# Optimization experiments

Measured on AMD Instinct MI355X. Metric: run time of the kernel, lower is better.

The kernel has to match this reference:

```python
import jax, jax.numpy as jnp
from jax import lax
import numpy as np

D_MODEL = 1024
BATCH = 8
SEQ = 8192
DEPTH = 2

CTX_LEN = 256
GRID_W = 64
HEAD_DIM = 64
A_Q_HEADS = 6
A_KV_HEADS = 2
F_GROUPS = 4
F_GROUP_CH = 64
C_Q_HEADS = 6
C_KV_HEADS = 2
WINDOW = 128
Q_BLOCK = 128
ROPE_THETA = 10000.0
AXIS_ROT = HEAD_DIM // 2
D_FF = -(-8 * D_MODEL // (3 * 256)) * 256
NORM_EPS = 1e-6
NEG_INF = -1e30

Q_A_W = A_Q_HEADS * HEAD_DIM
KV_A_W = A_KV_HEADS * HEAD_DIM
F_W = F_GROUPS * F_GROUP_CH
Q_C_W = C_Q_HEADS * HEAD_DIM
KV_C_W = C_KV_HEADS * HEAD_DIM
IN_WIDTH = Q_A_W + 2 * KV_A_W + F_W + Q_C_W + 2 * KV_C_W
MIX_WIDTH = Q_A_W + F_W + Q_C_W


def rms_norm(x, g):
    xf = x.astype(jnp.float32)
    y = xf * lax.rsqrt(jnp.mean(xf * xf, axis=-1, keepdims=True) + NORM_EPS)
    return (y * g.astype(jnp.float32)).astype(x.dtype)


def adaln(cond, w_ada, b_ada):
    m = jax.nn.silu(cond) @ w_ada + b_ada
    return jnp.split(m, 6, axis=-1)


def axial_rope_tables(n_tokens):
    rows = n_tokens // GRID_W
    row = jnp.repeat(jnp.arange(rows, dtype=jnp.float32), GRID_W)
    col = jnp.tile(jnp.arange(GRID_W, dtype=jnp.float32), rows)
    inv_freq = ROPE_THETA ** (-jnp.arange(0, AXIS_ROT, 2, dtype=jnp.float32) / AXIS_ROT)
    ang = jnp.concatenate([row[:, None] * inv_freq, col[:, None] * inv_freq], axis=-1)
    return jnp.cos(ang), jnp.sin(ang)


def apply_rope(x, cos, sin):
    xf = x.astype(jnp.float32)
    half = HEAD_DIM // 2
    x1, x2 = xf[..., :half], xf[..., half:]
    c = cos[None, :, None, :]
    s = sin[None, :, None, :]
    return jnp.concatenate([x1 * c - x2 * s, x2 * c + x1 * s], axis=-1).astype(x.dtype)


def gqa_logits(q, k):
    b, lq, h, dh = q.shape
    kvh = k.shape[2]
    qg = q.reshape(b, lq, kvh, h // kvh, dh)
    return jnp.einsum('bqhgd,bkhd->bhgqk', qg, k, preferred_element_type=jnp.float32) * (dh ** -0.5)


def gqa_combine(p, v):
    o = jnp.einsum('bhgqk,bkhd->bqhgd', p.astype(v.dtype), v)
    return o.reshape(o.shape[0], o.shape[1], -1)


def sink_logits(sink, like):
    kvh, g = like.shape[1], like.shape[2]
    return jnp.broadcast_to(sink.astype(jnp.float32).reshape(1, kvh, g, 1, 1), like.shape[:-1] + (1,))


def dense_attention(q, k, v, sink=None):
    s = gqa_logits(q, k)
    if sink is None:
        return gqa_combine(jax.nn.softmax(s, axis=-1), v)
    s = jnp.concatenate([s, sink_logits(sink, s)], axis=-1)
    p = jax.nn.softmax(s, axis=-1)[..., :-1]
    return gqa_combine(p, v)


def global_attention(q, k, v, k_ctx, v_ctx):
    b, s, h, dh = q.shape
    nb = s // Q_BLOCK
    k_all = jnp.concatenate([k_ctx, k], axis=1)
    v_all = jnp.concatenate([v_ctx, v], axis=1)
    qb = jnp.moveaxis(q.reshape(b, nb, Q_BLOCK, h, dh), 1, 0)
    ob = lax.map(lambda qi: dense_attention(qi, k_all, v_all), qb)
    return jnp.moveaxis(ob, 0, 1).reshape(b, s, h * dh)


def window_attention(q, k, v, k_ctx, v_ctx, sink):
    b, s, h, dh = q.shape
    nb = s // Q_BLOCK
    band = Q_BLOCK + 2 * WINDOW
    n_ctx = k_ctx.shape[1]
    pad = ((0, 0), (WINDOW, WINDOW), (0, 0), (0, 0))
    kp = jnp.pad(k, pad)
    vp = jnp.pad(v, pad)
    qb = jnp.moveaxis(q.reshape(b, nb, Q_BLOCK, h, dh), 1, 0)
    qi_idx = jnp.arange(Q_BLOCK)[:, None]
    kj = jnp.arange(band)[None, :]
    in_window = jnp.abs(kj - WINDOW - qi_idx) <= WINDOW

    def one_block(args):
        qi, n = args
        start = n * Q_BLOCK
        kb = lax.dynamic_slice_in_dim(kp, start, band, axis=1)
        vb = lax.dynamic_slice_in_dim(vp, start, band, axis=1)
        kpos = start - WINDOW + kj
        valid = in_window & (kpos >= 0) & (kpos < s)
        s_loc = jnp.where(valid, gqa_logits(qi, kb), NEG_INF)
        s_ctx = gqa_logits(qi, k_ctx)
        logits = jnp.concatenate([s_loc, s_ctx, sink_logits(sink, s_loc)], axis=-1)
        p = jax.nn.softmax(logits, axis=-1)
        return gqa_combine(p[..., :band], vb) + gqa_combine(p[..., band:band + n_ctx], v_ctx)

    ob = lax.map(one_block, (qb, jnp.arange(nb)))
    return jnp.moveaxis(ob, 0, 1).reshape(b, s, h * dh)


def fourier_mix(u):
    b, l, _ = u.shape
    ug = u.astype(jnp.float32).reshape(b, l, F_GROUPS, F_GROUP_CH)
    f = jnp.fft.fftn(ug, axes=(1, 3), norm='ortho').real
    return f.reshape(b, l, F_W).astype(u.dtype)


def mixer_inputs(h, w_in, q_norm, k_norm, rope):
    b, l, _ = h.shape
    widths = (Q_A_W, KV_A_W, KV_A_W, F_W, Q_C_W, KV_C_W, KV_C_W)
    points = [int(p) for p in np.cumsum(widths)[:-1]]
    qa, ka, va, fb, qc, kc, vc = jnp.split(h @ w_in, points, axis=-1)
    qa = rms_norm(qa.reshape(b, l, A_Q_HEADS, HEAD_DIM), q_norm)
    ka = rms_norm(ka.reshape(b, l, A_KV_HEADS, HEAD_DIM), k_norm)
    va = va.reshape(b, l, A_KV_HEADS, HEAD_DIM)
    qc = qc.reshape(b, l, C_Q_HEADS, HEAD_DIM)
    kc = kc.reshape(b, l, C_KV_HEADS, HEAD_DIM)
    vc = vc.reshape(b, l, C_KV_HEADS, HEAD_DIM)
    if rope is not None:
        cos, sin = rope
        qa, ka = apply_rope(qa, cos, sin), apply_rope(ka, cos, sin)
        qc, kc = apply_rope(qc, cos, sin), apply_rope(kc, cos, sin)
    return qa, ka, va, fb, qc, kc, vc


def swiglu(h, w_gate, w_up, w_down):
    return (jax.nn.silu(h @ w_gate) * (h @ w_up)) @ w_down


def setup_inputs(seed: int = 0) -> dict:
    key = jax.random.key(seed)
    ks = jax.random.split(key, 18)
    n = jax.random.normal
    f32 = jnp.float32
    return {
        'x': n(ks[0], (BATCH, SEQ, D_MODEL), f32),
        'c': n(ks[1], (BATCH, D_MODEL), f32),
        'ctx': n(ks[2], (BATCH, CTX_LEN, D_MODEL), f32),
        'c_ctx': n(ks[3], (D_MODEL,), f32),
        'w_ada': 0.02 * n(ks[4], (DEPTH, D_MODEL, 6 * D_MODEL), f32),
        'b_ada': 0.01 * n(ks[5], (DEPTH, 6 * D_MODEL), f32),
        'g_mix': 1.0 + 0.05 * n(ks[6], (DEPTH, D_MODEL), f32),
        'g_ffn': 1.0 + 0.05 * n(ks[7], (DEPTH, D_MODEL), f32),
        'w_in': n(ks[8], (DEPTH, D_MODEL, IN_WIDTH), f32) * D_MODEL ** -0.5,
        'q_norm': 1.0 + 0.05 * n(ks[9], (DEPTH, HEAD_DIM), f32),
        'k_norm': 1.0 + 0.05 * n(ks[10], (DEPTH, HEAD_DIM), f32),
        'sink': 0.5 * n(ks[11], (DEPTH, C_Q_HEADS), f32),
        'w_out': n(ks[12], (DEPTH, MIX_WIDTH, D_MODEL), f32) * MIX_WIDTH ** -0.5,
        'w_gate': n(ks[13], (DEPTH, D_MODEL, D_FF), f32) * D_MODEL ** -0.5,
        'w_up': n(ks[14], (DEPTH, D_MODEL, D_FF), f32) * D_MODEL ** -0.5,
        'w_down': n(ks[15], (DEPTH, D_FF, D_MODEL), f32) * D_FF ** -0.5,
        'g_final': 1.0 + 0.05 * n(ks[16], (D_MODEL,), f32),
    }


def reference(x, c, ctx, c_ctx, w_ada, b_ada, g_mix, g_ffn, w_in, q_norm, k_norm, sink, w_out, w_gate, w_up, w_down, g_final):
    rope = axial_rope_tables(x.shape[1])
    for l in range(DEPTH):
        update_ctx = l < DEPTH - 1
        sh1, sc1, gt1, sh2, sc2, gt2 = [m[:, None, :] for m in adaln(c, w_ada[l], b_ada[l])]
        csh1, csc1, cgt1, csh2, csc2, cgt2 = adaln(c_ctx, w_ada[l], b_ada[l])
        h = rms_norm(x, g_mix[l]) * (1 + sc1) + sh1
        hc = rms_norm(ctx, g_mix[l]) * (1 + csc1) + csh1
        qa, ka, va, fb, qc, kc, vc = mixer_inputs(h, w_in[l], q_norm[l], k_norm[l], rope)
        qac, kac, vac, fbc, qcc, kcc, vcc = mixer_inputs(hc, w_in[l], q_norm[l], k_norm[l], None)
        o = jnp.concatenate([
            global_attention(qa, ka, va, kac, vac),
            fourier_mix(fb),
            window_attention(qc, kc, vc, kcc, vcc, sink[l]),
        ], axis=-1)
        x = x + gt1 * (o @ w_out[l])
        x = x + gt2 * swiglu(rms_norm(x, g_ffn[l]) * (1 + sc2) + sh2, w_gate[l], w_up[l], w_down[l])
        if update_ctx:
            oc = jnp.concatenate([
                dense_attention(qac, kac, vac),
                fourier_mix(fbc),
                dense_attention(qcc, kcc, vcc, sink[l]),
            ], axis=-1)
            ctx = ctx + cgt1 * (oc @ w_out[l])
            ctx = ctx + cgt2 * swiglu(rms_norm(ctx, g_ffn[l]) * (1 + csc2) + csh2, w_gate[l], w_up[l], w_down[l])
    return rms_norm(x, g_final)
```

## Files before the change

kernel.hip:

```cpp
#include <hip/hip_runtime.h>
#include <hip/hip_cooperative_groups.h>
#include <cstdio>
#include <cstdint>
#include <hip/hip_bf16.h>
#include <cmath>
namespace pg8 {
#define PG8_LAS __attribute__((address_space(3)))
typedef unsigned short bf16_t;
typedef short bf16x8 __attribute__((ext_vector_type(8)));
typedef float f32x4 __attribute__((ext_vector_type(4)));
typedef unsigned u32x4 __attribute__((ext_vector_type(4)));
constexpr int BM = 256, BK = 64, HALF = 128, HTB = HALF * BK * 2  , STAGE_BYTES = 8 * HTB, NXCD = 8, WGM = 4;

__host__ __device__ __forceinline__ int lds_byte(int r, int c) { const int st = (r >> 4) * 2 + (c >> 5), rr = r & 15, cc = c & 31, ob = rr * 64 + cc * 2; return st * 1024 + (ob ^ (((ob >> 9) & 1) << 5)); }
__host__ __device__ __forceinline__ void stage_rc(int b, int& R, int& C) { const int st = b / 1024, sb = b % 1024, swz = sb ^ (((sb >> 9) & 1) << 5); R = (st >> 1) * 16 + swz / 64; C = (st & 1) * 32 + (swz % 64) / 2; }
__host__ __device__ __forceinline__ int perm32(int rho) { const int n = rho >> 4, i = rho & 15; return 8 * (i >> 2) + 4 * n + (i & 3); }

struct Unit { int pm, pn; };
struct Gemm { const bf16_t* A; const bf16_t* Bt; int M, N, K; };

struct StaticOrder {
    int nM, nN, nwg, G, c;
    __host__ __device__ void init(int M, int N, int G_, int c_) { nM = M / BM; nN = N / BM; nwg = nM * nN; G = G_; c = c_; }
    __host__ __device__ bool next(int i, Unit& u) const {
        const long L = (long)i * G + c; if (L >= nwg) return false;
        int wgid = (int)L; { const int q = nwg / NXCD, r = nwg % NXCD, xcd = wgid % NXCD, off = wgid / NXCD; wgid = (xcd < r ? xcd * (q + 1) : r * (q + 1) + (xcd - r) * q) + off; }
        const int nig = WGM * nN, gid = wgid / nig, fm = gid * WGM, gsz = (nM - fm) < WGM ? (nM - fm) : WGM;
        u.pm = fm + ((wgid % nig) % gsz); u.pn = (wgid % nig) / gsz; return true;
    }
    __device__ __forceinline__ void a_ready(const Unit&) const {}
    __device__ __forceinline__ void done(const Unit&) const {}
};

__device__ __forceinline__ unsigned cvt_pk_bf16(float lo, float hi) { unsigned r; asm volatile("v_cvt_pk_bf16_f32 %0, %1, %2" : "=v"(r) : "v"(lo), "v"(hi)); return r; }
typedef float f32x2 __attribute__((ext_vector_type(2)));
template <int XM> __device__ __forceinline__ float lane_xor_add(float v) {
    if constexpr (XM == 32) { const auto rr = __builtin_amdgcn_permlane32_swap(__float_as_uint(v), __float_as_uint(v), false, false); return __uint_as_float(rr[0]) + __uint_as_float(rr[1]); }
    else return v + __uint_as_float((unsigned)__builtin_amdgcn_ds_swizzle((int)__float_as_uint(v), (XM << 10) | 0x1f));
}
typedef unsigned u32x4 __attribute__((ext_vector_type(4)));
constexpr float QK_C2 = 0.125f * 1.4426950408889634f;
constexpr int BR_TILES = 33;

struct RowOrder {
    StaticOrder s; int mode, nn;
    __host__ __device__ void init(int N, int G_, int c_, int mode_) { mode = mode_; nn = N / BM; s.init(mode_ == 1 ? 65536 : 67584, N, G_, c_); }
    __host__ __device__ bool next(int i, Unit& u) const {
        if (mode == 2) { if (i != 0 || s.c >= 8 * nn) return false; u.pm = (s.c / nn) * 33; u.pn = s.c % nn; return true; }
        if (!s.next(i, u)) return false; if (mode == 1) u.pm = u.pm + (u.pm >> 5) + 1; return true; }
    __device__ __forceinline__ void a_ready(const Unit&) const {}
    __device__ __forceinline__ void done(const Unit&) const {}
};

struct EpiInProj {
    static constexpr bool PERM = true, AFTER_DRAIN = false;
    bf16_t* P; bf16_t* UT; bf16_t* UTc; const float* qn; const float* kn;
    __device__ __forceinline__ void operator()(const f32x4 (&acc)[2][2][4][2], const Unit& u, int wr, int wc, int fr, int fq) const {
        const int b = u.pm / BR_TILES, pt = u.pm % BR_TILES; const bool is_ctx = (pt == 0);
        const int slot = u.pn * 4 + wc;
        const int rloc = wr * 64 + fr;
        if (slot >= 20) {
            const int which = (slot - 20) >> 2, g = (slot - 20) & 3, qi = fr & 3; const bool r1 = (fr & 1) != 0, h1 = (fr & 2) != 0;
            const unsigned selB = r1 ? 0x03020706u : 0x05040100u;
            bf16_t* base; size_t pitch;
            if (is_ctx) { base = UTc + (size_t)(b * 256 + g * 64) * 512 + which * 256 + (rloc - qi); pitch = 512; }
            else { base = UT + (size_t)(b * 256 + g * 64) * 16384 + which * 8192 + (pt - 1) * 256 + (rloc - qi); pitch = 16384; }
            typedef unsigned u32x2 __attribute__((ext_vector_type(2)));
#pragma unroll
            for (int ai = 0; ai < 2; ++ai)
#pragma unroll
                for (int m = 0; m < 4; ++m)
#pragma unroll
                    for (int bj = 0; bj < 2; ++bj)
#pragma unroll
                        for (int n = 0; n < 2; ++n) { const f32x4 v = acc[ai][bj][m][n]; const unsigned w0 = cvt_pk_bf16(v[0], v[1]), w1 = cvt_pk_bf16(v[2], v[3]);
                            const unsigned snd = h1 ? w0 : w1, rcv = (unsigned)__builtin_amdgcn_update_dpp(0, (int)snd, 0x4E, 0xF, 0xF, true);
                            const unsigned a0 = h1 ? rcv : w0, a1 = h1 ? w1 : rcv;
                            const unsigned p0 = (unsigned)__builtin_amdgcn_update_dpp(0, (int)a0, 0xB1, 0xF, 0xF, true), p1 = (unsigned)__builtin_amdgcn_update_dpp(0, (int)a1, 0xB1, 0xF, 0xF, true);
                            u32x2 x; x.x = __builtin_amdgcn_perm(p0, a0, selB); x.y = __builtin_amdgcn_perm(p1, a1, selB);
                            *(u32x2*)(base + (size_t)(32 * bj + 8 * fq + 4 * n + qi) * pitch + ai * 128 + m * 16) = x; }
            return;
        }
        const bool isq = slot < 6 || (slot >= 10 && slot < 16);
        const bool isk = slot == 6 || slot == 7 || slot == 16 || slot == 17;
        const bool donorm = slot < 8;
        const bool dorope = (isq || isk) && !is_ctx;
        const float* gam = slot < 6 ? qn : kn;
        f32x4 gv[2][2];
#pragma unroll
        for (int bj = 0; bj < 2; ++bj)
#pragma unroll
            for (int n = 0; n < 2; ++n) gv[bj][n] = donorm ? *(const f32x4*)(gam + 32 * bj + 8 * fq + 4 * n) : (f32x4){1.f, 1.f, 1.f, 1.f};
        const float qs = isq ? QK_C2 : 1.f;
        bf16_t* orow0 = P + (size_t)(u.pm * 256 + rloc) * 1280 + slot * 64 + 8 * fq;
        float rf[2][4];
#pragma unroll
        for (int n = 0; n < 2; ++n)
#pragma unroll
            for (int j = 0; j < 4; ++j) rf[n][j] = __builtin_amdgcn_exp2f(-(float)((8 * fq + 4 * n + j) & 15) * (13.287712379549449f / 16.0f)) * 0.15915494309189535f;
        const int tl0 = (pt - 1) * 256 + rloc;
#pragma unroll
        for (int ai = 0; ai < 2; ++ai)
#pragma unroll
            for (int m = 0; m < 4; ++m) {
                f32x4 v[2][2];
#pragma unroll
                for (int bj = 0; bj < 2; ++bj)
#pragma unroll
                    for (int n = 0; n < 2; ++n) v[bj][n] = acc[ai][bj][m][n];
                if (donorm) {
                    float ss = 0.f;
#pragma unroll
                    for (int bj = 0; bj < 2; ++bj)
#pragma unroll
                        for (int n = 0; n < 2; ++n) ss += (v[bj][n][0] * v[bj][n][0] + v[bj][n][1] * v[bj][n][1]) + (v[bj][n][2] * v[bj][n][2] + v[bj][n][3] * v[bj][n][3]);
                    ss = lane_xor_add<16>(ss); ss = lane_xor_add<32>(ss);
                    const float rs = 1.0f / sqrtf(ss * (1.0f / 64.0f) + 1e-6f);
#pragma unroll
                    for (int bj = 0; bj < 2; ++bj)
#pragma unroll
                        for (int n = 0; n < 2; ++n) v[bj][n] = v[bj][n] * rs * gv[bj][n];
                }
                if (dorope) {
                    const int tl = tl0 + ai * 128 + m * 16; const float fp = (float)(fq >= 2 ? (tl & 63) : (tl >> 6));
#pragma unroll
                    for (int n = 0; n < 2; ++n) {
                        f32x4 cc, sn;
#pragma unroll
                        for (int j = 0; j < 4; ++j) { const float rev = __builtin_amdgcn_fractf(fp * rf[n][j]); cc[j] = __builtin_amdgcn_cosf(rev); sn[j] = __builtin_amdgcn_sinf(rev); }
                        const f32x4 x1 = v[0][n], x2 = v[1][n];
                        v[0][n] = x1 * cc - x2 * sn; v[1][n] = x2 * cc + x1 * sn;
                    }
                }
#pragma unroll
                for (int bj = 0; bj < 2; ++bj) {
                    const f32x4 v0 = v[bj][0] * qs, v1 = v[bj][1] * qs;
                    u32x4 w; w.x = cvt_pk_bf16(v0[0], v0[1]); w.y = cvt_pk_bf16(v0[2], v0[3]); w.z = cvt_pk_bf16(v1[0], v1[1]); w.w = cvt_pk_bf16(v1[2], v1[3]);
                    *(u32x4*)(orow0 + (size_t)(ai * 128 + m * 16) * 1280 + 32 * bj) = w;
                }
            }
    }
};

struct EpiFourier {
    static constexpr bool PERM = true, AFTER_DRAIN = false;
    bf16_t* O; int mode; float scale;
    __device__ __forceinline__ void operator()(const f32x4 (&acc)[2][2][4][2], const Unit& u, int wr, int wc, int fr, int fq) const {
        const size_t row0 = mode ? (size_t)(u.pn >> 5) * 8448 + 256 + (u.pn & 31) : (size_t)u.pn * 8448; const int rstride = mode ? 32 : 1;
        bf16_t* base = O + row0 * 1024 + 384 + wc * 32 + 8 * fq;
// ... 420 lines not shown
  #undef RESC
  #undef ROT
}
constexpr int ATTN_LDS_BYTES=LDS_BYTES;
#undef SBAR
#undef WAIT_BAR
}
namespace cg = cooperative_groups;
#define LAS __attribute__((address_space(3)))
typedef unsigned short u16;
typedef unsigned v4u __attribute__((ext_vector_type(4)));
typedef float f32x4 __attribute__((ext_vector_type(4)));
#define LDS_WAIT() asm volatile("s_waitcnt lgkmcnt(0)" ::: "memory")
#define XB_TMO      128
#define XB_XCNT(j)  (256  + 64 * (j))
#define XB_XSUB(j)  (1280 + 64 * (j))
#define XB_XGEN(j)  (2304 + 64 * (j))
#define XB_TOP      3328
#define XB_TOPGEN   3392
#define XCD_BAR_WORDS 3456
#define XB_SPIN_CAP (1u << 18)

__device__ __forceinline__ unsigned xb_ld(unsigned* p)              { return __hip_atomic_load(p, __ATOMIC_RELAXED, __HIP_MEMORY_SCOPE_AGENT); }
__device__ __forceinline__ unsigned xb_add(unsigned* p, unsigned v) { return __hip_atomic_fetch_add(p, v, __ATOMIC_RELAXED, __HIP_MEMORY_SCOPE_AGENT); }
__device__ __forceinline__ unsigned xb_xcc_id() { return (unsigned)__builtin_amdgcn_s_getreg((3 << 11) | 20) & 0xFu; }
#define XB_SPIN(cond, bar) do { unsigned _sp = 0; while (cond) { __builtin_amdgcn_s_sleep(1); \
    if ((++_sp & 255u) == 0u) { if (xb_ld(&(bar)[XB_TMO])) break; if (_sp > XB_SPIN_CAP) { atomicAdd(&(bar)[XB_TMO], 1u); break; } } } } while (0)

struct XcdBarrier {
    unsigned* bar; unsigned x;
    volatile LAS unsigned* st;
};

__device__ __forceinline__ XcdBarrier xcd_barrier_post(unsigned* bar, volatile LAS unsigned* st) {
    XcdBarrier b; b.bar = bar; b.x = xb_xcc_id(); b.st = st;
    if (threadIdx.x == 0) (void)xb_add(&bar[XB_XCNT(b.x)], 1u);
    return b;
}
__device__ __forceinline__ void xcd_barrier_complete(unsigned* bar, unsigned x, unsigned& nloc, unsigned& nx) {
    const unsigned G = gridDim.x * gridDim.y * gridDim.z;
    unsigned sum, cnt, mine, sp = 0u;
    for (;;) {
        sum = 0u; cnt = 0u; mine = 0u;
#pragma unroll
        for (unsigned j = 0; j < 16; ++j) { const unsigned c = xb_ld(&bar[XB_XCNT(j)]); sum += c; cnt += (c > 0u) ? 1u : 0u; mine = (j == x) ? c : mine; }
        if (sum == G) break;
        __builtin_amdgcn_s_sleep(1);
        if ((++sp & 255u) == 0u) { if (xb_ld(&bar[XB_TMO])) break; if (sp > XB_SPIN_CAP) { atomicAdd(&bar[XB_TMO], 1u); break; } }
    }
    nloc = mine > 0u ? mine : 1u; nx = cnt > 0u ? cnt : 1u;
}

__device__ __forceinline__ void xcd_barrier(const XcdBarrier& b) {
    asm volatile("s_waitcnt vmcnt(0)" ::: "memory");
    __syncthreads();
    if (threadIdx.x == 0) {
        unsigned* bar = b.bar;
        __builtin_amdgcn_s_waitcnt(0);
        unsigned nloc = b.st[0], nx = b.st[1];
        if (nloc == 0u) { xcd_barrier_complete(bar, b.x, nloc, nx); b.st[0] = nloc; b.st[1] = nx; }
        const unsigned old = xb_add(&bar[XB_XSUB(b.x)], 1u);
        const unsigned gen = old / nloc;
        if (old + 1u == (gen + 1u) * nloc) {
            __builtin_amdgcn_fence(__ATOMIC_RELEASE, "agent");
            asm volatile("s_waitcnt vmcnt(0)" ::: "memory");
            const unsigned og = xb_add(&bar[XB_TOP], 1u);
            const unsigned tg = og / nx;
            if (og + 1u == (tg + 1u) * nx) xb_add(&bar[XB_TOPGEN], 1u);
            else XB_SPIN(xb_ld(&bar[XB_TOPGEN]) == tg, bar);
            __builtin_amdgcn_fence(__ATOMIC_ACQUIRE, "agent");
            xb_add(&bar[XB_XGEN(b.x)], 1u);
            asm volatile("s_waitcnt vmcnt(0)" ::: "memory");
        } else {
            XB_SPIN(xb_ld(&bar[XB_XGEN(b.x)]) == gen, bar);
            __builtin_amdgcn_fence(__ATOMIC_ACQUIRE, "agent");
            asm volatile("s_waitcnt vmcnt(0)" ::: "memory");
        }
    }
    __syncthreads();
}


constexpr int NWAVES = 8, NTHREADS = NWAVES * 64;
constexpr int DM = 1024, NB = 8, SEQ = 8192, CTX = 256, BR = SEQ + CTX, MROWS = NB * BR, NIN = 1792, PQW = 1280, FF = 2816, NGU = 2 * FF;
constexpr size_t MiB = 1u << 20;
constexpr size_t WS_PART = 1 * MiB;
constexpr size_t WS_MOD = 8 * MiB;
constexpr size_t WS_TC = 9 * MiB;
constexpr size_t WS_ROPE = 10 * MiB;
constexpr size_t WS_W = 12 * MiB, W_LAYER = 22 * MiB, W_IN = 0, W_OUT = 3 * MiB + 512 * 1024, W_GU = W_OUT + 2 * MiB, W_DN = W_GU + 11 * MiB;
constexpr size_t WS_G = 56 * MiB;
constexpr size_t WS_P = WS_G, WS_O = WS_P + 165 * MiB, WS_UT = WS_O + 132 * MiB, WS_UTC = WS_UT + 64 * MiB;
constexpr size_t WS_H = WS_G + 363 * MiB;
constexpr size_t WS_X = WS_H + 132 * MiB;
constexpr size_t WS_UF = WS_X + 264 * MiB;
constexpr size_t WS_END = WS_UF + 64 * MiB;
static_assert(WS_W + 2 * W_LAYER <= WS_G && WS_UTC + 2 * MiB <= WS_H && W_DN + 5 * MiB + 512 * 1024 <= W_LAYER, "d_ws map");
constexpr int RING_BYTES = 131072, LDS_BYTES = 147456;

struct Args { const float* in[17]; float* out; unsigned char* ws; };

__device__ __forceinline__ float wave_sum(float v) {
    v = pg8::lane_xor_add<1>(v); v = pg8::lane_xor_add<2>(v); v = pg8::lane_xor_add<4>(v); v = pg8::lane_xor_add<8>(v); v = pg8::lane_xor_add<16>(v); v = pg8::lane_xor_add<32>(v);
    return v;
}
__device__ __forceinline__ unsigned pk2(float lo, float hi) { return pg8::cvt_pk_bf16(lo, hi); }

__device__ __forceinline__ void tr_item(const float* W, int K, int N, u16* WT, int k0, int n0, int drow0, LAS float* scr, int lane) {
#pragma unroll 8
    for (int i = 0; i < 32; ++i) { const int kk = 2 * i + (lane >> 5); scr[kk * 33 + (lane & 31)] = W[(size_t)(k0 + kk) * N + n0 + (lane & 31)]; }
    LDS_WAIT(); asm volatile("" ::: "memory");
    const int c = lane & 7;
#pragma unroll
    for (int j = 0; j < 4; ++j) { const int n = (lane >> 3) + 8 * j; const LAS float* s = scr + (8 * c) * 33 + n;
        v4u o; o.x = pk2(s[0 * 33], s[1 * 33]); o.y = pk2(s[2 * 33], s[3 * 33]); o.z = pk2(s[4 * 33], s[5 * 33]); o.w = pk2(s[6 * 33], s[7 * 33]);
        *(v4u*)(WT + (size_t)(drow0 + n) * K + k0 + 8 * c) = o; }
    LDS_WAIT(); asm volatile("" ::: "memory");
}
__device__ __forceinline__ void fmix_item(const float* Win, u16* WinT, int item, LAS float* scr, int lane) {
    const int g = item & 3, k0 = (item >> 2) * 32;
    LAS float* tabc = scr + 32 * 65; LAS float* tabs = tabc + 64;
    tabc[lane] = __builtin_amdgcn_cosf((float)lane * (1.0f / 64.0f)); tabs[lane] = __builtin_amdgcn_sinf((float)lane * (1.0f / 64.0f));
#pragma unroll 8
    for (int i = 0; i < 32; ++i) scr[i * 65 + lane] = Win[(size_t)(k0 + i) * 1536 + 640 + g * 64 + lane];
    LDS_WAIT(); asm volatile("" ::: "memory");
    float ac[32], as[32];
#pragma unroll
    for (int kk = 0; kk < 32; ++kk) { ac[kk] = 0.f; as[kk] = 0.f; }
#pragma unroll 2
    for (int c = 0; c < 64; ++c) { const int ti = (c * lane) & 63; const float tc = tabc[ti], ts = tabs[ti];
#pragma unroll
        for (int kk = 0; kk < 32; ++kk) { const float w = scr[kk * 65 + c]; ac[kk] += w * tc; as[kk] += w * ts; } }
    const int drow = 128 * (lane >> 5) + 32 * g + (lane & 31);
    u16* dc = WinT + (size_t)(1280 + drow) * 1024 + k0; u16* ds = WinT + (size_t)(1536 + drow) * 1024 + k0;
#pragma unroll
    for (int q = 0; q < 4; ++q) {
        v4u o; o.x = pk2(ac[8 * q], ac[8 * q + 1]); o.y = pk2(ac[8 * q + 2], ac[8 * q + 3]); o.z = pk2(ac[8 * q + 4], ac[8 * q + 5]); o.w = pk2(ac[8 * q + 6], ac[8 * q + 7]);
        *(v4u*)(dc + 8 * q) = o;
        v4u p; p.x = pk2(as[8 * q], as[8 * q + 1]); p.y = pk2(as[8 * q + 2], as[8 * q + 3]); p.z = pk2(as[8 * q + 4], as[8 * q + 5]); p.w = pk2(as[8 * q + 6], as[8 * q + 7]);
        *(v4u*)(ds + 8 * q) = p; }
    LDS_WAIT(); asm volatile("" ::: "memory");
}
__device__ __forceinline__ void ada_item(const float* c, const float* c_ctx, const float* w_ada, float* part, int item, LAS float* scr, int lane) {
    const int cb = item % 96, s = (item / 96) & 15, l = item / (96 * 16);
#pragma unroll
    for (int r = 0; r < 9; ++r) { const float v = (r < 8) ? c[r * 1024 + s * 64 + lane] : c_ctx[s * 64 + lane]; scr[r * 64 + lane] = v / (1.0f + __expf(-v)); }
    LDS_WAIT(); asm volatile("" ::: "memory");
    float acc[9];
#pragma unroll
    for (int r = 0; r < 9; ++r) acc[r] = 0.f;
    const float* wp = w_ada + (size_t)l * 1024 * 6144 + (size_t)(s * 64) * 6144 + cb * 64 + lane;
#pragma unroll 8
    for (int kk = 0; kk < 64; ++kk) { const float w = wp[(size_t)kk * 6144];
#pragma unroll
        for (int r = 0; r < 9; ++r) acc[r] += scr[r * 64 + kk] * w; }
#pragma unroll
    for (int r = 0; r < 9; ++r) part[((size_t)(s * 2 + l) * 9 + r) * 6144 + cb * 64 + lane] = acc[r];
    LDS_WAIT(); asm volatile("" ::: "memory");
}

__device__ __forceinline__ void norm_row_bf16(const float* xrow, const float* A, const float* B, u16* orow, int lane) {
    const f32x4* xr = (const f32x4*)xrow + lane; const f32x4* ar = (const f32x4*)A + lane; const f32x4* br = (const f32x4*)B + lane;
    f32x4 v[4]; float s = 0.f;
#pragma unroll
    for (int j = 0; j < 4; ++j) { v[j] = xr[64 * j]; s += (v[j].x * v[j].x + v[j].y * v[j].y) + (v[j].z * v[j].z + v[j].w * v[j].w); }
    const float rstd = 1.0f / sqrtf(wave_sum(s) * (1.0f / 1024.0f) + 1e-6f);
    unsigned long long* o8 = (unsigned long long*)orow + lane;
#pragma unroll
    for (int j = 0; j < 4; ++j) { const f32x4 y = v[j] * rstd * ar[64 * j] + br[64 * j];
        o8[64 * j] = (unsigned long long)pk2(y.x, y.y) | ((unsigned long long)pk2(y.z, y.w) << 32); }
}

__device__ __forceinline__ void conv_weights(const float* w_in_, const float* w_out_, const float* w_gate_, const float* w_up_, const float* w_down_, u16* wbase, int l, int gwx, int ngwx, LAS float* scr, int lane) {
    constexpr int I_IN = 16 * 40, I_OUT = 16 * 32, I_GT = 16 * 88, I_DN = 44 * 32, I_LAYER = I_IN + I_OUT + 2 * I_GT + I_DN;
    u16* wl = wbase + (size_t)l * (W_LAYER / 2);
    for (int it = gwx; it < I_LAYER; it += ngwx) { int r = it;
        if (r < I_IN) { const int kb = r / 40, nb0 = r % 40, nb = nb0 < 20 ? nb0 : nb0 + 8;
            const int n0 = nb * 32, slot = n0 < 640 ? n0 / 64 : (n0 - 896) / 64 + 10, bj = (n0 & 63) >> 5;
            tr_item(w_in_ + (size_t)l * 1024 * 1536, 1024, 1536, wl + W_IN / 2, kb * 64, n0, 256 * (slot >> 2) + 128 * bj + 32 * (slot & 3), scr, lane); continue; }
        r -= I_IN;
        if (r < I_OUT) { const int kb = r / 32, nb = r % 32; tr_item(w_out_ + (size_t)l * 1024 * 1024, 1024, 1024, wl + W_OUT / 2, kb * 64, nb * 32, nb * 32, scr, lane); continue; }
        r -= I_OUT;
        if (r < 2 * I_GT) { const int up = r / I_GT; r %= I_GT; const int kb = r / 88, nb = r % 88, n0 = nb * 32;
            tr_item((up ? w_up_ : w_gate_) + (size_t)l * 1024 * FF, 1024, FF, wl + W_GU / 2, kb * 64, n0, 256 * (n0 >> 7) + 128 * up + (n0 & 127), scr, lane); continue; }
        r -= 2 * I_GT;
        { const int kb = r / 32, nb = r % 32; tr_item(w_down_ + (size_t)l * FF * 1024, FF, 1024, wl + W_DN / 2, kb * 64, nb * 32, nb * 32, scr, lane); }
    }
    for (int it = gwx; it < 128; it += ngwx) fmix_item(w_in_ + (size_t)l * 1024 * 1536, wl + W_IN / 2, it, scr, lane);
}

__device__ constexpr float FFT_C32[16] = {1.000000000f, 0.980785280f, 0.923879533f, 0.831469612f, 0.707106781f, 0.555570233f, 0.382683432f, 0.195090322f, 0.000000000f, -0.195090322f, -0.382683432f, -0.555570233f, -0.707106781f, -0.831469612f, -0.923879533f, -0.980785280f};
__device__ constexpr float FFT_S32[16] = {0.000000000f, 0.195090322f, 0.382683432f, 0.555570233f, 0.707106781f, 0.831469612f, 0.923879533f, 0.980785280f, 1.000000000f, 0.980785280f, 0.923879533f, 0.831469612f, 0.707106781f, 0.555570233f, 0.382683432f, 0.195090322f};
template <int HALF> __device__ __forceinline__ void fft32_stage(float (&xr)[32], float (&xi)[32]) {
#pragma unroll
    for (int blk = 0; blk < 32; blk += 2 * HALF)
#pragma unroll
        for (int j = 0; j < HALF; ++j) { const int i0 = blk + j, i1 = i0 + HALF, m = j * (16 / HALF);
            const float tr = xr[i0] - xr[i1], ti = xi[i0] - xi[i1]; xr[i0] += xr[i1]; xi[i0] += xi[i1];
            if (m == 0) { xr[i1] = tr; xi[i1] = ti; }
            else if (m == 8) { xr[i1] = ti; xi[i1] = -tr; }
            else { const float c = FFT_C32[m], s = FFT_S32[m]; xr[i1] = tr * c + ti * s; xi[i1] = ti * c - tr * s; } }
}
__device__ __forceinline__ constexpr int bitrev5(int k) { return ((k & 1) << 4) | ((k & 2) << 2) | (k & 4) | ((k & 8) >> 2) | ((k & 16) >> 4); }
__device__ __forceinline__ void fft32_item(const u16* utrow, u16* Zb, int b, int n, int l2) {
    unsigned wre[32], wim[32], ox[32], oy[32];
#pragma unroll
    for (int j = 0; j < 32; ++j) { wre[j] = *(const unsigned*)(utrow + 256 * j + l2); wim[j] = *(const unsigned*)(utrow + 8192 + 256 * j + l2); }
#pragma unroll
    for (int h = 0; h < 2; ++h) {
        float xr[32], xi[32];
#pragma unroll
        for (int j = 0; j < 32; ++j) { xr[j] = __uint_as_float(h ? (wre[j] & 0xffff0000u) : (wre[j] << 16)); xi[j] = -__uint_as_float(h ? (wim[j] & 0xffff0000u) : (wim[j] << 16)); }
        fft32_stage<16>(xr, xi); fft32_stage<8>(xr, xi); fft32_stage<4>(xr, xi); fft32_stage<2>(xr, xi); fft32_stage<1>(xr, xi);
#pragma unroll
        for (int k1 = 0; k1 < 32; ++k1) { const float yx = xr[bitrev5(k1)], yy = xi[bitrev5(k1)];
            const float rev = (float)((k1 * (l2 + h)) & 8191) * (1.0f / 8192.0f); const float ca = __builtin_amdgcn_cosf(rev), sa = __builtin_amdgcn_sinf(rev);
            const float zx = yx * ca + yy * sa, zy = yy * ca - yx * sa;
            if (h == 0) { ox[k1] = pk2(zx, 0.f); oy[k1] = pk2(-zy, 0.f); } else { ox[k1] |= pk2(0.f, zx); oy[k1] |= pk2(0.f, -zy); } }
    }
#pragma unroll
    for (int k1 = 0; k1 < 32; ++k1) { u16* zp = Zb + ((size_t)((b * 32 + k1) * 256 + n)) * 512 + l2; *(unsigned*)zp = ox[k1]; *(unsigned*)(zp + 256) = oy[k1]; }
}

template <bool FINAL, bool SRC16> __device__ __forceinline__ void norm4_rows(const void* x0v, const float* A, const float* B, void* o0, int lane) {
    f32x4 v[4][4]; float s[4];
#pragma unroll
    for (int r = 0; r < 4; ++r)
#pragma unroll
        for (int j = 0; j < 4; ++j) {
            if (SRC16) { typedef unsigned u32x2 __attribute__((ext_vector_type(2))); const u32x2 w = ((const u32x2*)((const u16*)x0v + (size_t)r * 1024))[lane + 64 * j];
                v[r][j] = (f32x4){__uint_as_float(w.x << 16), __uint_as_float(w.x & 0xffff0000u), __uint_as_float(w.y << 16), __uint_as_float(w.y & 0xffff0000u)}; }
            else v[r][j] = ((const f32x4*)((const float*)x0v + (size_t)r * 1024))[lane + 64 * j]; }
#pragma unroll
    for (int r = 0; r < 4; ++r) { s[r] = 0.f;
#pragma unroll
        for (int j = 0; j < 4; ++j) s[r] += (v[r][j].x * v[r][j].x + v[r][j].y * v[r][j].y) + (v[r][j].z * v[r][j].z + v[r][j].w * v[r][j].w); }
#pragma unroll
    for (int r = 0; r < 4; ++r) { s[r] = pg8::lane_xor_add<1>(s[r]); s[r] = pg8::lane_xor_add<2>(s[r]); s[r] = pg8::lane_xor_add<4>(s[r]); s[r] = pg8::lane_xor_add<8>(s[r]); s[r] = pg8::lane_xor_add<16>(s[r]); s[r] = pg8::lane_xor_add<32>(s[r]); }
    f32x4 a[4], b[4];
#pragma unroll
    for (int j = 0; j < 4; ++j) { a[j] = ((const f32x4*)A)[lane + 64 * j]; b[j] = FINAL ? (f32x4){0.f, 0.f, 0.f, 0.f} : ((const f32x4*)B)[lane + 64 * j]; }
#pragma unroll
    for (int r = 0; r < 4; ++r) { const float rstd = 1.0f / sqrtf(s[r] * (1.0f / 1024.0f) + 1e-6f);
#pragma unroll
        for (int j = 0; j < 4; ++j) { const f32x4 y = v[r][j] * rstd * a[j] + b[j];
            if (FINAL) ((f32x4*)((float*)o0 + (size_t)r * 1024))[lane + 64 * j] = y;
            else ((unsigned long long*)((u16*)o0 + (size_t)r * 1024))[lane + 64 * j] = (unsigned long long)pk2(y.x, y.y) | ((unsigned long long)pk2(y.z, y.w) << 32); } }
}

__global__ void __launch_bounds__(NTHREADS, 2) hybrid_fwd(Args args) {
    extern __shared__ __attribute__((aligned(16))) unsigned char lds[];
    cg::grid_group grid = cg::this_grid();
    LAS unsigned char* ldsA = (LAS unsigned char*)lds;
#define PH_BASE() size_t wz_ = 0; asm volatile("" : "+s"(wz_)); unsigned char* ws = args.ws + wz_; int G = gridDim.x; asm volatile("" : "+s"(G)); int bx = blockIdx.x; asm volatile("" : "+s"(bx)); \
    const int vcu = (G % 8 == 0) ? (bx % 8) * (G / 8) + bx / 8 : bx; const int NGW = G * NWAVES, NGT = NGW * 64; (void)vcu; (void)NGT; (void)NGW
#define PH_IDS() int tid_o = threadIdx.x; asm volatile("" : "+v"(tid_o)); const int lane = tid_o & 63, wave = __builtin_amdgcn_readfirstlane(tid_o >> 6), gw = vcu * NWAVES + wave, gtid = gw * 64 + lane; (void)gtid; (void)gw
#define x_in (args.in[0])
#define c_in (args.in[1])
#define ctx_in (args.in[2])
#define cctx_in (args.in[3])
#define w_ada (args.in[4])
#define b_ada (args.in[5])
#define g_mix (args.in[6])
#define g_ffn (args.in[7])
#define w_in (args.in[8])
#define q_norm (args.in[9])
#define k_norm (args.in[10])
#define sink (args.in[11])
#define w_out (args.in[12])
#define w_gate (args.in[13])
#define w_up (args.in[14])
#define w_down (args.in[15])
#define g_final (args.in[16])
#define PART ((float*)(ws + WS_PART))
#define MOD ((float*)(ws + WS_MOD))
#define TC ((u16*)(ws + WS_TC))
#define ROPE ((float*)(ws + WS_ROPE))
#define Pb ((u16*)(ws + WS_P))
#define Ob ((u16*)(ws + WS_O))
#define UT ((u16*)(ws + WS_UT))
#define UTC ((u16*)(ws + WS_UTC))
#define Gb ((u16*)(ws + WS_G))
#define Hb ((u16*)(ws + WS_H))
#define X ((u16*)(ws + WS_X))
#define UF ((u16*)(ws + WS_UF))
#define FLAGS ((unsigned*)ws)
#define WL ((const u16*)(ws + WS_W + (size_t)l * W_LAYER))
#define MODL (MOD + (size_t)l * 9 * 6 * 1024)
#define GRID_BAR() do { XcdBarrier b_; b_.bar = (unsigned*)args.ws + 1024; b_.x = xb_xcc_id(); b_.st = (volatile LAS unsigned*)(ldsA + RING_BYTES + 64); xcd_barrier(b_); } while (0)

    {
        PH_BASE(); PH_IDS();
        LAS float* scr = (LAS float*)(ldsA + wave * 16384);
        if (bx == 0) { if (tid_o < 2) __hip_atomic_store(FLAGS + 64 * tid_o, 0u, __ATOMIC_RELAXED, __HIP_MEMORY_SCOPE_AGENT);
            for (int w = tid_o; w < XCD_BAR_WORDS; w += NTHREADS) __hip_atomic_store(FLAGS + 1024 + w, 0u, __ATOMIC_RELAXED, __HIP_MEMORY_SCOPE_AGENT); }
        if (tid_o < 2) ((volatile LAS unsigned*)(ldsA + RING_BYTES + 64))[tid_o] = 0u;
        for (int it = gw; it < 2 * 16 * 96; it += NGW) ada_item(c_in, cctx_in, w_ada, PART, it, scr, lane);
        for (int idx = gtid; idx < 256 * 64; idx += NGT) { const int k = idx >> 6, kk0 = (idx & 63) << 3; const bool sn = kk0 >= 256; const int l0 = kk0 & 255;
            float v[8];
#pragma unroll
            for (int j = 0; j < 8; ++j) { const float rev = (float)((k * (l0 + j)) & 255) * (1.0f / 256.0f); v[j] = sn ? -__builtin_amdgcn_sinf(rev) : __builtin_amdgcn_cosf(rev); }
            v4u o; o.x = pk2(v[0], v[1]); o.y = pk2(v[2], v[3]); o.z = pk2(v[4], v[5]); o.w = pk2(v[6], v[7]);
            *(v4u*)(TC + (size_t)idx * 8) = o; }
    }
    grid.sync();
    (void)xcd_barrier_post((unsigned*)args.ws + 1024, (volatile LAS unsigned*)(ldsA + RING_BYTES + 64));
    { PH_BASE(); PH_IDS();
    for (int idx = gtid; idx < 2 * 9 * 1024; idx += NGT) { const int col = idx & 1023, r = (idx >> 10) % 9, l = idx / 9216;
        float m[6];
#pragma unroll
        for (int w = 0; w < 6; ++w) { float a = b_ada[l * 6144 + w * 1024 + col];
            for (int s = 0; s < 16; ++s) a += PART[((size_t)(s * 2 + l) * 9 + r) * 6144 + w * 1024 + col];
            m[w] = a; }
        float* o = MOD + (size_t)((l * 9 + r) * 6) * 1024 + col;
        o[0] = g_mix[l * 1024 + col] * (1.0f + m[1]); o[1024] = m[0]; o[2048] = m[2];
        o[3072] = g_ffn[l * 1024 + col] * (1.0f + m[4]); o[4096] = m[3]; o[5120] = m[5]; }
    }
    GRID_BAR();

#pragma nounroll
    for (int l = 0; l < 2; ++l) {
        { PH_BASE(); PH_IDS();
        if (l == 0) {
            LAS float* scr = (LAS float*)(ldsA + wave * 16384);
            conv_weights(w_in, w_out, w_gate, w_up, w_down, (u16*)(ws + WS_W), 0, gw, NGW, scr, lane);
            for (int row = 4 * gw; row < MROWS; row += 4 * NGW) { const int b = row / BR, p = row % BR; const bool is_ctx = p < CTX; const int r = is_ctx ? 8 : b;
                norm4_rows<false, false>(is_ctx ? ctx_in + (size_t)(b * CTX + p) * DM : x_in + (size_t)(b * SEQ + p - CTX) * DM, MODL + (size_t)(r * 6 + 0) * 1024, MODL + (size_t)(r * 6 + 1) * 1024, Hb + (size_t)row * DM, lane); }
        } else {
            for (int q = gw; q < NB * CTX / 4; q += NGW) { const int row = (q >> 6) * BR + (q & 63) * 4;
                norm4_rows<false, true>(X + (size_t)row * DM, MODL + (size_t)(8 * 6 + 0) * 1024, MODL + (size_t)(8 * 6 + 1) * 1024, Hb + (size_t)row * DM, lane); }
        } }
        GRID_BAR();
#pragma nounroll
        for (int sp = 0; sp < 2; ++sp) {
            PH_BASE();
            if (sp == 1 && bx >= 56) { PH_IDS(); const int gw2 = (bx - 56) * NWAVES + wave, NGW2 = (G - 56) * NWAVES;
                for (int it = gw2; it < 2048 * 2; it += NGW2) { const int bn = it >> 1, l2 = ((it & 1) << 7) + 2 * lane;
                    fft32_item(UT + (size_t)bn * 16384, UF, bn >> 8, bn & 255, l2); } }
            else { pg8::Gemm g{Hb, WL + W_IN / 2, MROWS, NIN, DM}; pg8::RowOrder S; S.init(NIN, G, bx, sp == 0 ? 1 : 2);
                pg8::EpiInProj E{Pb, UT, UTC, q_norm + l * 64, k_norm + l * 64};
                pg8::gemm_phase<pg8::EpiInProj, pg8::RowOrder, true, true>(ldsA, g, S, E); }
            GRID_BAR();
        }
        {
            PH_BASE();
            const int pair = vcu >> 4, jj = vcu & 15, b = pair >> 1, kvh = pair & 1;
            const attn_body::bf16* Pa = (const attn_body::bf16*)Pb; attn_body::bf16* Oa = (attn_body::bf16*)Ob;
            const int cid = ((vcu & 31) != 0) ? (vcu & 31) - 1 + 31 * (vcu >> 5) : 1000;
            const int nA = 6 + ((l == 0 && cid < 96) ? 1 : 0);
            float mfix; { float gq = 0.f, gk = 0.f;
#pragma unroll 8
                for (int j = 0; j < 64; ++j) { gq = __builtin_fmaxf(gq, __builtin_fabsf(q_norm[l * 64 + j])); gk = __builtin_fmaxf(gk, __builtin_fabsf(k_norm[l * 64 + j])); }
                mfix = __uint_as_float(__builtin_amdgcn_readfirstlane(__float_as_uint(64.0f * 1.02f * 0.125f * 1.4426950408889634f * gq * gk))); }
            const bool fixm = mfix <= 48.0f;
#pragma nounroll
            for (int i = 0; i < nA; ++i) {
                const attn_body::bf16 *Qu, *Kh, *Vh; attn_body::bf16* Ou; int NT; float sk = -INFINITY;
                if (i < 6) { const int idx = i * 16 + jj, hq = kvh * 3 + (idx >> 5), qb = idx & 31; const size_t r0 = (size_t)b * BR;
                    Qu = Pa + (r0 + CTX + qb * 256) * PQW + hq * 64; Kh = Pa + r0 * PQW + (6 + kvh) * 64; Vh = Pa + r0 * PQW + (8 + kvh) * 64; Ou = Oa + (r0 + CTX + qb * 256) * 1024 + hq * 64; NT = 132; }
                else { const int ty = cid / 48, rem = cid % 48, cb = rem / 6, hq = rem % 6, ckv = hq / 3; const size_t r0 = (size_t)cb * BR;
                    const int qc = ty ? 10 + hq : hq, kc = ty ? 16 + ckv : 6 + ckv, vc = ty ? 18 + ckv : 8 + ckv, oc = ty ? 640 + hq * 64 : hq * 64;
                    Qu = Pa + r0 * PQW + qc * 64; Kh = Pa + r0 * PQW + kc * 64; Vh = Pa + r0 * PQW + vc * 64; Ou = Oa + r0 * 1024 + oc; NT = 4;
                    if (ty) sk = sink[l * 6 + hq] * 1.4426950408889634f; }
#ifndef NO_ATTN_A
                if (i < 6 && fixm) attn_body::attn_unit<8, false, true>(Qu, Kh, Vh, Ou, NT, 0, 0, sk, mfix, (char*)lds);
                else attn_body::attn_unit<8, false, false>(Qu, Kh, Vh, Ou, NT, 0, 0, sk, 0.f, (char*)lds);
#endif
            }
#pragma nounroll
            for (int i = 0; i < 6; ++i) {
                const int idx = i * 16 + jj, hq = kvh * 3 + (idx >> 5), qb = idx & 31, q0 = qb * 256; const size_t r0 = (size_t)b * BR;
                const int kb0 = q0 >= 128 ? q0 - 128 : 0, ke = q0 + 384 <= SEQ ? q0 + 384 : SEQ, NT = 4 + (ke - kb0) / 64;
#ifndef NO_ATTN_W
                attn_body::attn_unit<8, true, false>(Pa + (r0 + CTX + q0) * PQW + (10 + hq) * 64, Pa + r0 * PQW + (16 + kvh) * 64, Pa + r0 * PQW + (18 + kvh) * 64,
                                              Oa + (r0 + CTX + q0) * 1024 + 640 + hq * 64, NT, kb0, q0 - kb0, sink[l * 6 + hq] * 1.4426950408889634f, 0.f, (char*)lds);
#endif
            }
            __syncthreads();
            const int nF = (l == 0) ? 2 : 1;
#pragma nounroll
            for (int v = 0; v < nF; ++v) {
                pg8::Gemm g = v == 0 ? pg8::Gemm{TC, UF, 256, 65536, 512} : pg8::Gemm{TC, UTC, 256, 2048, 512};
                pg8::StaticOrder S; S.init(g.M, g.N, G, bx);
                pg8::EpiFourier E{Ob, v == 0 ? 1 : 0, v == 0 ? 0.001381067932004976f : 0.0078125f};
                pg8::gemm_phase<pg8::EpiFourier, pg8::StaticOrder, true, true>(ldsA, g, S, E);
                __syncthreads();
            }
        }
        GRID_BAR();
        { PH_BASE(); pg8::Gemm g{Ob, WL + W_OUT / 2, MROWS, DM, DM}; pg8::RowOrder S; S.init(DM, G, bx, l == 1);
          pg8::EpiResid E{l == 0 ? x_in : nullptr, l == 0 ? ctx_in : nullptr, X, MODL + 2 * 1024};
          pg8::gemm_phase<pg8::EpiResid, pg8::RowOrder, true, true>(ldsA, g, S, E); }
        GRID_BAR();
        { PH_BASE(); PH_IDS();
        for (int row = 4 * gw; row < MROWS; row += 4 * NGW) { const int b = row / BR, p = row % BR; const bool is_ctx = p < CTX; const int r = is_ctx ? 8 : b;
            if (l == 1 && is_ctx) continue;
            norm4_rows<false, true>(X + (size_t)row * DM, MODL + (size_t)(r * 6 + 3) * 1024, MODL + (size_t)(r * 6 + 4) * 1024, Hb + (size_t)row * DM, lane); } }
        GRID_BAR();
        { PH_BASE(); pg8::Gemm g{Hb, WL + W_GU / 2, MROWS, NGU, DM}; pg8::RowOrder S; S.init(NGU, G, bx, l == 1);
          pg8::EpiSwiglu E{Gb};
          pg8::gemm_phase<pg8::EpiSwiglu, pg8::RowOrder, true, true>(ldsA, g, S, E); }
        GRID_BAR();
        { const int nsp = (l == 0) ? 2 : 1;
#pragma nounroll
          for (int sp = 0; sp < nsp; ++sp) {
            PH_BASE();
            if (sp == 1 && bx >= 32) { PH_IDS(); const int gw2 = (bx - 32) * NWAVES + wave, NGW2 = (G - 32) * NWAVES;
                for (int q = gw2; q < NB * SEQ / 4; q += NGW2) { const int b = q >> 11, row = b * BR + CTX + ((q & 2047) << 2);
                    norm4_rows<false, true>(X + (size_t)row * DM, MOD + (size_t)((9 + b) * 6 + 0) * 1024, MOD + (size_t)((9 + b) * 6 + 1) * 1024, Hb + (size_t)row * DM, lane); }
                conv_weights(w_in, w_out, w_gate, w_up, w_down, (u16*)(ws + WS_W), 1, gw2, NGW2, (LAS float*)(ldsA + wave * 16384), lane); }
            else { pg8::Gemm g{Gb, WL + W_DN / 2, MROWS, DM, FF}; pg8::RowOrder S; S.init(DM, G, bx, sp == 0 ? 1 : 2);
                pg8::EpiResid E{nullptr, nullptr, X, MODL + 5 * 1024};
                pg8::gemm_phase<pg8::EpiResid, pg8::RowOrder, true, true>(ldsA, g, S, E); }
            GRID_BAR();
          } }
    }
    { PH_BASE(); PH_IDS();
    for (int row = 4 * gw; row < NB * SEQ; row += 4 * NGW) { const int b = row >> 13, t = row & 8191;
        norm4_rows<true, true>(X + (size_t)(b * BR + CTX + t) * DM, g_final, nullptr, args.out + (size_t)row * DM, lane); } }
}

extern "C" void kernel_launch(void* const* d_in, const int* in_sizes, int n_in, void* d_out, int out_size, void* d_ws, size_t ws_size, hipStream_t stream) {
    static int grid = 0;
    if (grid == 0) {
        if (n_in != 17 || in_sizes[0] != NB * SEQ * DM || out_size != NB * SEQ * DM || ws_size < WS_END) {
            fprintf(stderr, "kernel_launch: unexpected shapes (n_in %d, in0 %d, out %d, ws %zu, need %zu); nothing launched\n", n_in, n_in > 0 ? in_sizes[0] : -1, out_size, ws_size, (size_t)WS_END); grid = -1; return; }
        int dev = 0, cus = 0, per_cu = 0;
        if (hipGetDevice(&dev) != hipSuccess || hipDeviceGetAttribute(&cus, hipDeviceAttributeMultiprocessorCount, dev) != hipSuccess) { fprintf(stderr, "kernel_launch: device query failed\n"); grid = -1; return; }
        if (hipFuncSetAttribute((const void*)hybrid_fwd, hipFuncAttributeMaxDynamicSharedMemorySize, LDS_BYTES) != hipSuccess) { fprintf(stderr, "kernel_launch: hipFuncSetAttribute failed\n"); grid = -1; return; }
        if (hipOccupancyMaxActiveBlocksPerMultiprocessor(&per_cu, (const void*)hybrid_fwd, NTHREADS, LDS_BYTES) != hipSuccess || per_cu < 1) { fprintf(stderr, "kernel_launch: occupancy query says %d blocks per CU\n", per_cu); per_cu = 1; }
        (void)hipGetLastError();
        grid = cus;
        if (grid != 256) fprintf(stderr, "kernel_launch: %d CUs; the mixer phase's static schedule assumes 256\n", grid);
    }
    if (grid < 0) return;
    Args a{};
    for (int i = 0; i < 17; ++i) a.in[i] = (const float*)d_in[i];
    a.out = (float*)d_out; a.ws = (unsigned char*)d_ws;
    void* kargs[] = {&a};
    const hipError_t e = hipLaunchCooperativeKernel((const void*)hybrid_fwd, dim3(grid), dim3(NTHREADS), kargs, LDS_BYTES, stream);
    if (e != hipSuccess) fprintf(stderr, "kernel_launch: cooperative launch failed: %s (grid %d)\n", hipGetErrorString(e), grid);
}
```

Before: 5.682 ms.

## Exploit real-DFT conjugate symmetry to halve Fourier projection columns in input GEMM

The folded Fourier weights now carry a single real DFT table (cos for bins 0..32, sin for bins 1..31), so the input projection shrinks from 1792 to 1536 output columns. The imaginary-part rows for each bin are rebuilt from conjugate symmetry during the FFT stage and in a new context-row expansion pass that flips signs, avoiding the redundant second projection half. The FFT worker split and the WGM grouping factor also change. The cost is extra index arithmetic and an added per-batch copy loop with a block sync before the context Fourier GEMM.

```diff
diff --git a/kernel.hip b/kernel.hip
--- a/kernel.hip
+++ b/kernel.hip
@@ -10,7 +10,7 @@
 typedef short bf16x8 __attribute__((ext_vector_type(8)));
 typedef float f32x4 __attribute__((ext_vector_type(4)));
 typedef unsigned u32x4 __attribute__((ext_vector_type(4)));
-constexpr int BM = 256, BK = 64, HALF = 128, HTB = HALF * BK * 2  , STAGE_BYTES = 8 * HTB, NXCD = 8, WGM = 4;
+constexpr int BM = 256, BK = 64, HALF = 128, HTB = HALF * BK * 2  , STAGE_BYTES = 8 * HTB, NXCD = 8, WGM = 8;
 
 __host__ __device__ __forceinline__ int lds_byte(int r, int c) { const int st = (r >> 4) * 2 + (c >> 5), rr = r & 15, cc = c & 31, ob = rr * 64 + cc * 2; return st * 1024 + (ob ^ (((ob >> 9) & 1) << 5)); }
 __host__ __device__ __forceinline__ void stage_rc(int b, int& R, int& C) { const int st = b / 1024, sb = b % 1024, swz = sb ^ (((sb >> 9) & 1) << 5); R = (st >> 1) * 16 + swz / 64; C = (st & 1) * 32 + (swz % 64) / 2; }
@@ -60,11 +60,11 @@
         const int slot = u.pn * 4 + wc;
         const int rloc = wr * 64 + fr;
         if (slot >= 20) {
-            const int which = (slot - 20) >> 2, g = (slot - 20) & 3, qi = fr & 3; const bool r1 = (fr & 1) != 0, h1 = (fr & 2) != 0;
+            const int g = slot - 20, qi = fr & 3; const bool r1 = (fr & 1) != 0, h1 = (fr & 2) != 0;
             const unsigned selB = r1 ? 0x03020706u : 0x05040100u;
             bf16_t* base; size_t pitch;
-            if (is_ctx) { base = UTc + (size_t)(b * 256 + g * 64) * 512 + which * 256 + (rloc - qi); pitch = 512; }
-            else { base = UT + (size_t)(b * 256 + g * 64) * 16384 + which * 8192 + (pt - 1) * 256 + (rloc - qi); pitch = 16384; }
+            if (is_ctx) { base = UTc + (size_t)(b * 256 + g * 64) * 256 + (rloc - qi); pitch = 256; }
+            else { base = UT + (size_t)(b * 256 + g * 64) * 8192 + (pt - 1) * 256 + (rloc - qi); pitch = 8192; }
             typedef unsigned u32x2 __attribute__((ext_vector_type(2)));
 #pragma unroll
             for (int ai = 0; ai < 2; ++ai)
@@ -651,7 +651,7 @@
 
 
 constexpr int NWAVES = 8, NTHREADS = NWAVES * 64;
-constexpr int DM = 1024, NB = 8, SEQ = 8192, CTX = 256, BR = SEQ + CTX, MROWS = NB * BR, NIN = 1792, PQW = 1280, FF = 2816, NGU = 2 * FF;
+constexpr int DM = 1024, NB = 8, SEQ = 8192, CTX = 256, BR = SEQ + CTX, MROWS = NB * BR, NIN = 1536, PQW = 1280, FF = 2816, NGU = 2 * FF;
 constexpr size_t MiB = 1u << 20;
 constexpr size_t WS_PART = 1 * MiB;
 constexpr size_t WS_MOD = 8 * MiB;
@@ -693,21 +693,20 @@
 #pragma unroll 8
     for (int i = 0; i < 32; ++i) scr[i * 65 + lane] = Win[(size_t)(k0 + i) * 1536 + 640 + g * 64 + lane];
     LDS_WAIT(); asm volatile("" ::: "memory");
-    float ac[32], as[32];
-#pragma unroll
-    for (int kk = 0; kk < 32; ++kk) { ac[kk] = 0.f; as[kk] = 0.f; }
+    const int fqn = lane <= 32 ? lane : lane - 32; const LAS float* tab = lane <= 32 ? tabc : tabs;
+    float ac[32];
+#pragma unroll
+    for (int kk = 0; kk < 32; ++kk) ac[kk] = 0.f;
 #pragma unroll 2
-    for (int c = 0; c < 64; ++c) { const int ti = (c * lane) & 63; const float tc = tabc[ti], ts = tabs[ti];
-#pragma unroll
-        for (int kk = 0; kk < 32; ++kk) { const float w = scr[kk * 65 + c]; ac[kk] += w * tc; as[kk] += w * ts; } }
+    for (int c = 0; c < 64; ++c) { const float tv = tab[(c * fqn) & 63];
+#pragma unroll
+        for (int kk = 0; kk < 32; ++kk) ac[kk] += scr[kk * 65 + c] * tv; }
     const int drow = 128 * (lane >> 5) + 32 * g + (lane & 31);
-    u16* dc = WinT + (size_t)(1280 + drow) * 1024 + k0; u16* ds = WinT + (size_t)(1536 + drow) * 1024 + k0;
+    u16* dc = WinT + (size_t)(1280 + drow) * 1024 + k0;
 #pragma unroll
     for (int q = 0; q < 4; ++q) {
         v4u o; o.x = pk2(ac[8 * q], ac[8 * q + 1]); o.y = pk2(ac[8 * q + 2], ac[8 * q + 3]); o.z = pk2(ac[8 * q + 4], ac[8 * q + 5]); o.w = pk2(ac[8 * q + 6], ac[8 * q + 7]);
-        *(v4u*)(dc + 8 * q) = o;
-        v4u p; p.x = pk2(as[8 * q], as[8 * q + 1]); p.y = pk2(as[8 * q + 2], as[8 * q + 3]); p.z = pk2(as[8 * q + 4], as[8 * q + 5]); p.w = pk2(as[8 * q + 6], as[8 * q + 7]);
-        *(v4u*)(ds + 8 * q) = p; }
+        *(v4u*)(dc + 8 * q) = o; }
     LDS_WAIT(); asm volatile("" ::: "memory");
 }
 __device__ __forceinline__ void ada_item(const float* c, const float* c_ctx, const float* w_ada, float* part, int item, LAS float* scr, int lane) {
@@ -771,15 +770,15 @@
             else { const float c = FFT_C32[m], s = FFT_S32[m]; xr[i1] = tr * c + ti * s; xi[i1] = ti * c - tr * s; } }
 }
 __device__ __forceinline__ constexpr int bitrev5(int k) { return ((k & 1) << 4) | ((k & 2) << 2) | (k & 4) | ((k & 8) >> 2) | ((k & 16) >> 4); }
-__device__ __forceinline__ void fft32_item(const u16* utrow, u16* Zb, int b, int n, int l2) {
+__device__ __forceinline__ void fft32_item(const u16* ra, const u16* rb, bool hasb, float nsg, u16* Zb, int b, int n, int l2) {
     unsigned wre[32], wim[32], ox[32], oy[32];
 #pragma unroll
-    for (int j = 0; j < 32; ++j) { wre[j] = *(const unsigned*)(utrow + 256 * j + l2); wim[j] = *(const unsigned*)(utrow + 8192 + 256 * j + l2); }
+    for (int j = 0; j < 32; ++j) { wre[j] = *(const unsigned*)(ra + 256 * j + l2); wim[j] = hasb ? *(const unsigned*)(rb + 256 * j + l2) : 0u; }
 #pragma unroll
     for (int h = 0; h < 2; ++h) {
         float xr[32], xi[32];
 #pragma unroll
-        for (int j = 0; j < 32; ++j) { xr[j] = __uint_as_float(h ? (wre[j] & 0xffff0000u) : (wre[j] << 16)); xi[j] = -__uint_as_float(h ? (wim[j] & 0xffff0000u) : (wim[j] << 16)); }
+        for (int j = 0; j < 32; ++j) { xr[j] = __uint_as_float(h ? (wre[j] & 0xffff0000u) : (wre[j] << 16)); xi[j] = nsg * __uint_as_float(h ? (wim[j] & 0xffff0000u) : (wim[j] << 16)); }
         fft32_stage<16>(xr, xi); fft32_stage<8>(xr, xi); fft32_stage<4>(xr, xi); fft32_stage<2>(xr, xi); fft32_stage<1>(xr, xi);
 #pragma unroll
         for (int k1 = 0; k1 < 32; ++k1) { const float yx = xr[bitrev5(k1)], yy = xi[bitrev5(k1)];
@@ -849,6 +848,7 @@
 #define Ob ((u16*)(ws + WS_O))
 #define UT ((u16*)(ws + WS_UT))
 #define UTC ((u16*)(ws + WS_UTC))
+#define UTCC ((u16*)(ws + WS_ROPE))
 #define Gb ((u16*)(ws + WS_G))
 #define Hb ((u16*)(ws + WS_H))
 #define X ((u16*)(ws + WS_X))
@@ -903,11 +903,13 @@
 #pragma nounroll
         for (int sp = 0; sp < 2; ++sp) {
             PH_BASE();
-            if (sp == 1 && bx >= 56) { PH_IDS(); const int gw2 = (bx - 56) * NWAVES + wave, NGW2 = (G - 56) * NWAVES;
+            if (sp == 1 && bx >= 48) { PH_IDS(); const int gw2 = (bx - 48) * NWAVES + wave, NGW2 = (G - 48) * NWAVES;
                 for (int it = gw2; it < 2048 * 2; it += NGW2) { const int bn = it >> 1, l2 = ((it & 1) << 7) + 2 * lane;
-                    fft32_item(UT + (size_t)bn * 16384, UF, bn >> 8, bn & 255, l2); } }
+                    const int n = bn & 255, cp = n & 63, m = cp <= 32 ? cp : 64 - cp; const bool hasb = m >= 1 && m <= 31;
+                    const u16* ra = UT + (size_t)((bn & ~63) + m) * 8192;
+                    fft32_item(ra, ra + (size_t)32 * 8192, hasb, cp < 32 ? -1.0f : 1.0f, UF, bn >> 8, n, l2); } }
             else { pg8::Gemm g{Hb, WL + W_IN / 2, MROWS, NIN, DM}; pg8::RowOrder S; S.init(NIN, G, bx, sp == 0 ? 1 : 2);
-                pg8::EpiInProj E{Pb, UT, UTC, q_norm + l * 64, k_norm + l * 64};
+                pg8::EpiInProj E{Pb, UT, UTCC, q_norm + l * 64, k_norm + l * 64};
                 pg8::gemm_phase<pg8::EpiInProj, pg8::RowOrder, true, true>(ldsA, g, S, E); }
             GRID_BAR();
         }
@@ -949,6 +951,15 @@
             const int nF = (l == 0) ? 2 : 1;
 #pragma nounroll
             for (int v = 0; v < nF; ++v) {
+                if (v == 1 && bx < 8) {
+                    for (int idx = threadIdx.x; idx < 256 * 64; idx += NTHREADS) { const int n = idx >> 6, ch = idx & 63, which = ch >> 5, p0 = (ch & 31) << 3;
+                        const int cp = n & 63, m = cp <= 32 ? cp : 64 - cp; const bool hasb = m >= 1 && m <= 31;
+                        const u16* src = UTCC + (size_t)(bx * 256 + (n & ~63) + (which ? 32 + m : m)) * 256 + p0;
+                        v4u w = (which && !hasb) ? (v4u){0u, 0u, 0u, 0u} : *(const v4u*)src;
+                        if (which && cp > 32) { w.x ^= 0x80008000u; w.y ^= 0x80008000u; w.z ^= 0x80008000u; w.w ^= 0x80008000u; }
+                        *(v4u*)(UTC + (size_t)(bx * 256 + n) * 512 + which * 256 + p0) = w; }
+                    asm volatile("s_waitcnt vmcnt(0)" ::: "memory"); }
+                __syncthreads();
                 pg8::Gemm g = v == 0 ? pg8::Gemm{TC, UF, 256, 65536, 512} : pg8::Gemm{TC, UTC, 256, 2048, 512};
                 pg8::StaticOrder S; S.init(g.M, g.N, G, bx);
                 pg8::EpiFourier E{Ob, v == 0 ? 1 : 0, v == 0 ? 0.001381067932004976f : 0.0078125f};
```

After: 5.581 ms (median of 2 runs). About the same (-1.8%).
